# Kernel optimization log

Hardware: AMD Instinct MI355X
Metric: run time of the kernel (lower is better)

## Reference

```python
"""One inference step of a 1-layer hybrid streaming encoder (chunk-causal, CHUNK=64 frames).

Layer: adaLN-modulated RMSNorm -> parallel token mixers on the same normalised input
(A: HGRN2 gated linear recurrence with state expansion; B: chunked attention over own chunk
+ 8 previous chunks with a learned clipped relative-position bias), each branch projected to
D_MODEL, merged by per-channel sigmoid gates from the input, one output projection, gated residual;
then adaLN-modulated RMSNorm -> SwiGLU FFN, gated residual. Final RMSNorm.

Inputs:
  x_prompt (BATCH, SEQ, D_MODEL), x_sample (DEC_BATCH, DEC_SEQ, D_MODEL)
  c_prompt (BATCH, D_MODEL), c_sample (DEC_BATCH, D_MODEL)
  state_hgrn (DEPTH, DEC_BATCH, H_A, DK_A, DV_A)            recurrent matrix state of mixer A
  cache_k, cache_v (DEPTH, DEC_BATCH, min(WINDOW, PAST_LEN), H_B, DH_B)  newest rows of mixer B
  weights (leading DEPTH axis), norm_final (D_MODEL,)
Returns the tuple
  (y_prompt (BATCH, SEQ, D_MODEL),
   y_sample (DEC_BATCH, DEC_SEQ, D_MODEL),
   state_hgrn_prompt (DEPTH, BATCH, H_A, DK_A, DV_A),
   cache_k_prompt, cache_v_prompt (DEPTH, BATCH, min(WINDOW, SEQ), H_B, DH_B),
   state_hgrn_sample (DEPTH, DEC_BATCH, H_A, DK_A, DV_A),
   cache_k_sample, cache_v_sample (DEPTH, DEC_BATCH, DEC_SEQ, H_B, DH_B))
"""
import jax, jax.numpy as jnp
from jax import lax
import numpy as np

D_MODEL = 1024
BATCH = 2
SEQ = 16384
DEPTH = 1
DEC_BATCH = 32
DEC_SEQ = 64
PAST_LEN = 2048

CHUNK = 64
H_A = 4
DK_A = 128
DV_A = 128
K_A = H_A * DK_A
V_A = H_A * DV_A
H_B = 8
DH_B = 64
W_B = H_B * DH_B
N_PAST_CHUNKS = 8
WINDOW = N_PAST_CHUNKS * CHUNK
REL_CLIP = 128
NUM_REL = CHUNK + REL_CLIP
D_FF = -(-8 * D_MODEL // (3 * 256)) * 256
SPLIT_SIZES = [K_A, K_A, V_A, V_A, W_B, W_B, W_B, D_MODEL, D_MODEL]
IN_COLS = int(sum(SPLIT_SIZES))
EPS = 1e-6
NEG = -1e30


def rmsnorm(x, g):
    xf = x.astype(jnp.float32)
    y = xf * lax.rsqrt(jnp.mean(xf * xf, axis=-1, keepdims=True) + EPS) * g.astype(jnp.float32)
    return y.astype(x.dtype)


def hgrn2_recurrence(q, logf, k, v, s0):
    b, l = q.shape[:2]
    c = CHUNK if l % CHUNK == 0 else l
    n = l // c

    def to_chunks(t):
        return t.reshape(b, n, c, *t.shape[2:]).swapaxes(0, 1)

    tri = jnp.tril(jnp.ones((c, c), dtype=bool))

    def step(s, inp):
        qc, lfc, kc, vc = inp
        cum = jnp.cumsum(lfc, axis=1)
        tot = cum[:, -1]
        ref = cum[:, c // 2][:, None]
        a = jnp.einsum('bthk,bshk->bhts', qc * jnp.exp(cum - ref), kc * jnp.exp(ref - cum))
        a = jnp.where(tri, a, 0.0)
        o = (jnp.einsum('bhts,bshv->bthv', a, vc)
             + jnp.einsum('bthk,bhkv->bthv', qc * jnp.exp(cum), s))
        s_new = (jnp.exp(tot)[..., None] * s
                 + jnp.einsum('bshk,bshv->bhkv', kc * jnp.exp(tot[:, None] - cum), vc))
        return s_new, o

    s_fin, o = lax.scan(step, s0, (to_chunks(q), to_chunks(logf), to_chunks(k), to_chunks(v)))
    o = o.swapaxes(0, 1).reshape(b, l, *o.shape[3:])
    return o, s_fin


def band_attention(q, k, v, q_pos, k_pos, rel_bias):
    s = jnp.einsum('bqhd,bkhd->bhqk', q, k).astype(jnp.float32) * (DH_B ** -0.5)
    dist = q_pos[:, None] - k_pos[None, :]
    bias = rel_bias.astype(jnp.float32)[:, jnp.clip(dist, -(CHUNK - 1), REL_CLIP) + (CHUNK - 1)]
    qc = (q_pos // CHUNK)[:, None]
    kc = (k_pos // CHUNK)[None, :]
    mask = (k_pos[None, :] >= 0) & (kc <= qc) & (qc - kc <= N_PAST_CHUNKS)
    s = jnp.where(mask[None, None], s + bias[None], NEG)
    p = jax.nn.softmax(s, axis=-1).astype(v.dtype)
    return jnp.einsum('bhqk,bkhd->bqhd', p, v)


def prompt_band_attention(q, k, v, rel_bias):
    b, l, h, d = q.shape
    n = l // CHUNK
    pad = ((0, 0), (WINDOW, 0), (0, 0), (0, 0))
    kp = jnp.pad(k, pad)
    vp = jnp.pad(v, pad)

    def one_chunk(i):
        start = i * CHUNK
        qc = lax.dynamic_slice_in_dim(q, start, CHUNK, axis=1)
        kc = lax.dynamic_slice_in_dim(kp, start, WINDOW + CHUNK, axis=1)
        vc = lax.dynamic_slice_in_dim(vp, start, WINDOW + CHUNK, axis=1)
        q_pos = start + jnp.arange(CHUNK, dtype=jnp.int32)
        k_pos = start - WINDOW + jnp.arange(WINDOW + CHUNK, dtype=jnp.int32)
        return band_attention(qc, kc, vc, q_pos, k_pos, rel_bias)

    o = lax.map(one_chunk, jnp.arange(n, dtype=jnp.int32))
    return o.swapaxes(0, 1).reshape(b, l, h, d)


def mixer(h, lb, w_in, hgrn_out_norm, w_branch_a, rel_bias, w_branch_b, w_out, s0, kv_cache):
    b, l, _ = h.shape
    p = h @ w_in
    qa, fa, ia, ga, qb, kb, vb, gate_a, gate_b = jnp.split(
        p, list(np.cumsum(SPLIT_SIZES)[:-1]), axis=-1)
    f = lb + (1.0 - lb) * jax.nn.sigmoid(fa.astype(jnp.float32))
    logf = jnp.log(f).reshape(b, l, H_A, DK_A)
    k_a = (1.0 - f).reshape(b, l, H_A, DK_A)
    q_a = jax.nn.silu(qa.astype(jnp.float32)).reshape(b, l, H_A, DK_A)
    v_a = ia.astype(jnp.float32).reshape(b, l, H_A, DV_A)
    o_a, s_fin = hgrn2_recurrence(q_a, logf, k_a, v_a, s0.astype(jnp.float32))
    o_a = o_a * lax.rsqrt(jnp.mean(o_a * o_a, axis=-1, keepdims=True) + EPS)
    o_a = (o_a.reshape(b, l, V_A) * hgrn_out_norm.astype(jnp.float32)).astype(h.dtype)
    y_a = (o_a * jax.nn.silu(ga)) @ w_branch_a
    q_b = qb.reshape(b, l, H_B, DH_B)
    k_b = kb.reshape(b, l, H_B, DH_B)
    v_b = vb.reshape(b, l, H_B, DH_B)
    if kv_cache is None:
        o_b = prompt_band_attention(q_b, k_b, v_b, rel_bias)
        keep = min(WINDOW, l)
        k_rows, v_rows = k_b[:, l - keep:], v_b[:, l - keep:]
    else:
        ck, cv = kv_cache
        w = ck.shape[1]
        q_pos = PAST_LEN + jnp.arange(l, dtype=jnp.int32)
        k_pos = jnp.concatenate([PAST_LEN - w + jnp.arange(w, dtype=jnp.int32), q_pos])
        o_b = band_attention(q_b, jnp.concatenate([ck, k_b], axis=1),
                             jnp.concatenate([cv, v_b], axis=1), q_pos, k_pos, rel_bias)
        k_rows, v_rows = k_b, v_b
    y_b = o_b.reshape(b, l, W_B) @ w_branch_b
    y = (jax.nn.sigmoid(gate_a) * y_a + jax.nn.sigmoid(gate_b) * y_b) @ w_out
    return y, s_fin.astype(h.dtype), k_rows, v_rows


def trunk(x, c, states, caches_k, caches_v, w_ada, b_ada, norm_mix, w_in, hgrn_lb_logits,
          hgrn_out_norm, w_branch_a, rel_bias, w_branch_b, w_out, norm_ffn, w_ffn_in,
          w_ffn_out, norm_final):
    b = x.shape[0]
    lb_all = jnp.cumsum(jax.nn.softmax(hgrn_lb_logits.astype(jnp.float32), axis=0), axis=0)
    new_s, new_k, new_v = [], [], []
    for layer in range(DEPTH):
        mod = jax.nn.silu(c) @ w_ada[layer] + b_ada[layer]
        sh1, sc1, g1, sh2, sc2, g2 = jnp.split(mod[:, None, :], 6, axis=-1)
        h = rmsnorm(x, norm_mix[layer]) * (1.0 + sc1) + sh1
        if states is None:
            s0 = jnp.zeros((b, H_A, DK_A, DV_A), jnp.float32)
            kv = None
        else:
            s0 = states[layer]
            kv = (caches_k[layer], caches_v[layer])
        y, s_fin, k_rows, v_rows = mixer(h, lb_all[layer], w_in[layer], hgrn_out_norm[layer],
                                         w_branch_a[layer], rel_bias[layer], w_branch_b[layer],
                                         w_out[layer], s0, kv)
        x = x + g1 * y
        h = rmsnorm(x, norm_ffn[layer]) * (1.0 + sc2) + sh2
        a, u = jnp.split(h @ w_ffn_in[layer], 2, axis=-1)
        x = x + g2 * ((jax.nn.silu(a) * u) @ w_ffn_out[layer])
        new_s.append(s_fin)
        new_k.append(k_rows)
        new_v.append(v_rows)
    return rmsnorm(x, norm_final), jnp.stack(new_s), jnp.stack(new_k), jnp.stack(new_v)


def setup_inputs(seed: int = 0) -> dict:
    key = jax.random.key(seed)
    ks = jax.random.split(key, 24)
    f32 = jnp.float32

    def nrm(k, shape, scale=1.0):
        return jax.random.normal(k, shape, f32) * scale

    cache_rows = min(WINDOW, PAST_LEN)
    return {
        'x_prompt': nrm(ks[0], (BATCH, SEQ, D_MODEL)),
        'x_sample': nrm(ks[1], (DEC_BATCH, DEC_SEQ, D_MODEL)),
        'c_prompt': nrm(ks[2], (BATCH, D_MODEL)),
        'c_sample': nrm(ks[3], (DEC_BATCH, D_MODEL)),
        'state_hgrn': nrm(ks[4], (DEPTH, DEC_BATCH, H_A, DK_A, DV_A), 0.5),
        'cache_k': nrm(ks[5], (DEPTH, DEC_BATCH, cache_rows, H_B, DH_B)),
        'cache_v': nrm(ks[6], (DEPTH, DEC_BATCH, cache_rows, H_B, DH_B)),
        'w_ada': nrm(ks[7], (DEPTH, D_MODEL, 6 * D_MODEL), 0.5 * D_MODEL ** -0.5),
        'b_ada': nrm(ks[8], (DEPTH, 6 * D_MODEL), 0.02),
        'norm_mix': 1.0 + nrm(ks[9], (DEPTH, D_MODEL), 0.05),
        'w_in': nrm(ks[10], (DEPTH, D_MODEL, IN_COLS), D_MODEL ** -0.5),
        'hgrn_lb_logits': nrm(ks[11], (DEPTH + 1, K_A), 0.1),
        'hgrn_out_norm': 1.0 + nrm(ks[12], (DEPTH, V_A), 0.05),
        'w_branch_a': nrm(ks[13], (DEPTH, V_A, D_MODEL), V_A ** -0.5),
        'rel_bias': nrm(ks[14], (DEPTH, H_B, NUM_REL), 0.5),
        'w_branch_b': nrm(ks[15], (DEPTH, W_B, D_MODEL), W_B ** -0.5),
        'w_out': nrm(ks[16], (DEPTH, D_MODEL, D_MODEL), D_MODEL ** -0.5),
        'norm_ffn': 1.0 + nrm(ks[17], (DEPTH, D_MODEL), 0.05),
        'w_ffn_in': nrm(ks[18], (DEPTH, D_MODEL, 2 * D_FF), D_MODEL ** -0.5),
        'w_ffn_out': nrm(ks[19], (DEPTH, D_FF, D_MODEL), D_FF ** -0.5),
        'norm_final': 1.0 + nrm(ks[20], (D_MODEL,), 0.05),
    }


def reference(x_prompt, x_sample, c_prompt, c_sample, state_hgrn, cache_k, cache_v, w_ada, b_ada,
              norm_mix, w_in, hgrn_lb_logits, hgrn_out_norm, w_branch_a, rel_bias, w_branch_b,
              w_out, norm_ffn, w_ffn_in, w_ffn_out, norm_final):
    y_prompt, s_p, k_p, v_p = trunk(x_prompt, c_prompt, None, None, None, w_ada, b_ada, norm_mix,
                                    w_in, hgrn_lb_logits, hgrn_out_norm, w_branch_a, rel_bias,
                                    w_branch_b, w_out, norm_ffn, w_ffn_in, w_ffn_out, norm_final)
    y_sample, s_s, k_s, v_s = trunk(x_sample, c_sample, state_hgrn, cache_k, cache_v, w_ada, b_ada,
                                    norm_mix, w_in, hgrn_lb_logits, hgrn_out_norm, w_branch_a,
                                    rel_bias, w_branch_b, w_out, norm_ffn, w_ffn_in, w_ffn_out,
                                    norm_final)
    return (y_prompt, y_sample, s_p, k_p, v_p, s_s, k_s, v_s)
```

## Files before the change

kernel.hip:

```cpp
#include <hip/hip_runtime.h>
#include <hip/hip_cooperative_groups.h>
#include <cstdio>
#include <cstdint>
namespace cg = cooperative_groups;
#ifndef PROBE_DUP
#define PROBE_DUP 0
#endif

#define DI __device__ __forceinline__
#define LAS __attribute__((address_space(3)))
typedef unsigned short bf16_t;
typedef short bf16x8 __attribute__((ext_vector_type(8)));
typedef float f32x4 __attribute__((ext_vector_type(4)));
typedef float f32x2 __attribute__((ext_vector_type(2)));
typedef float f32x16 __attribute__((ext_vector_type(16)));
typedef unsigned u32x4 __attribute__((ext_vector_type(4)));
typedef unsigned u32x2 __attribute__((ext_vector_type(2)));
typedef __bf16 bf2_t __attribute__((ext_vector_type(2)));

constexpr int D = 1024, TP = 32768, TS = 2048, T = TP + TS, NCH = T / 64, NBATCH = 34;
constexpr int INC = 5632, FF = 2816;
constexpr float EPS = 1e-6f, LOG2E = 1.4426950408889634f;
constexpr size_t OFF_Y = 0, OFF_SP = (size_t)T * D, OFF_KP = OFF_SP + 131072, OFF_VP = OFF_KP + 524288, OFF_SS = OFF_VP + 524288,
                 OFF_KS = OFF_SS + 2097152, OFF_VS = OFF_KS + 1048576, OUT_TOTAL = OFF_VS + 1048576;
constexpr size_t MiB = 1u << 20;
constexpr size_t WS_MOD = 1 * MiB, WS_DEC = 2 * MiB, WS_SC = 4 * MiB, WS_WADA = 5 * MiB, WS_WIN = 17 * MiB, WS_WAB = 28 * MiB, WS_WO = 30 * MiB,
                 WS_WFI = 32 * MiB, WS_WFO = 43 * MiB, WS_H = 50 * MiB, WS_QOB = 118 * MiB, WS_KA = 186 * MiB, WS_VA = 220 * MiB, WS_GA = 254 * MiB,
                 WS_KB = 288 * MiB, WS_VB = 322 * MiB, WS_CUM = 356 * MiB, WS_SST = 424 * MiB, WS_END = 492 * MiB;
constexpr size_t WS_U = WS_H, WS_M = WS_KA, WS_HID = WS_KA, WS_X1B = WS_QOB, WS_X2B = WS_H;
constexpr size_t WS_BAR = 0, BAR_BYTES = 16384;
constexpr int LDS_BYTES = 140 * 1024, LDS_ST_OFF = 136 * 1024;

struct Params {
    const float *x_prompt, *x_sample, *c_prompt, *c_sample, *state, *cache_k, *cache_v, *w_ada, *b_ada, *norm_mix, *w_in, *lb_logits, *out_norm,
                *w_a, *rel_bias, *w_b, *w_out, *norm_ffn, *w_ffn_in, *w_ffn_out, *norm_final;
    float* out; unsigned char* ws;
};

DI int fresh_tid() { int t = threadIdx.x; asm volatile("" : "+v"(t)); return t; }
DI int launder(int v) { asm volatile("" : "+v"(v)); return v; }
DI unsigned pk2(float a, float b) { f32x2 v = {a, b}; bf2_t r = __builtin_convertvector(v, bf2_t); return __builtin_bit_cast(unsigned, r); }
DI float bflo(unsigned u) { return __uint_as_float(u << 16); }
DI float bfhi(unsigned u) { return __uint_as_float(u & 0xffff0000u); }
DI float bf2f(short s) { return __uint_as_float(((unsigned)(unsigned short)s) << 16); }
DI float sigm(float x) { return __builtin_amdgcn_rcpf(1.f + __expf(-x)); }
DI float silu(float x) { return x * sigm(x); }
DI int batch_of(int r) { return r < TP ? (r >> 14) : 2 + ((r - TP) >> 6); }
DI int crow(int reg, int h) { return (reg & 3) + 8 * (reg >> 2) + 4 * h; }
DI bf16x8 pack8(const f32x16& x, int s) {
    u32x4 p; p.x = pk2(x[8 * s], x[8 * s + 1]); p.y = pk2(x[8 * s + 2], x[8 * s + 3]); p.z = pk2(x[8 * s + 4], x[8 * s + 5]); p.w = pk2(x[8 * s + 6], x[8 * s + 7]);
    return __builtin_bit_cast(bf16x8, p);
}
DI bf16x8 pack8f(const float* v) { u32x4 p; p.x = pk2(v[0], v[1]); p.y = pk2(v[2], v[3]); p.z = pk2(v[4], v[5]); p.w = pk2(v[6], v[7]); return __builtin_bit_cast(bf16x8, p); }
DI bf16x8 ident_frag(int ks, int l31, int hf) {
    const int jj = l31 - 16 * ks - 8 * hf; bf16x8 r;
#pragma unroll
    for (int j = 0; j < 8; ++j) r[j] = (j == jj) ? (short)0x3F80 : (short)0;
    return r;
}
#define MFMA32(a, b, c) __builtin_amdgcn_mfma_f32_32x32x16_bf16((a), (b), (c), 0, 0, 0)
DI f32x16 zero16() { f32x16 z;
#pragma unroll
    for (int i = 0; i < 16; ++i) z[i] = 0.f; return z; }

namespace pg8 {
constexpr int BM = 256, BK = 64, HALF = 128, HTB = HALF * BK * 2, STAGE_BYTES = 8 * HTB, NXCD = 8, WGM = 8;
__host__ __device__ __forceinline__ int lds_byte(int r, int c) { const int st = (r >> 4) * 2 + (c >> 5), rr = r & 15, cc = c & 31, ob = rr * 64 + cc * 2; return st * 1024 + (ob ^ (((ob >> 9) & 1) << 5)); }
__host__ __device__ __forceinline__ void stage_rc(int b, int& R, int& C) { const int st = b / 1024, sb = b % 1024, swz = sb ^ (((sb >> 9) & 1) << 5); R = (st >> 1) * 16 + swz / 64; C = (st & 1) * 32 + (swz % 64) / 2; }
__host__ __device__ __forceinline__ int perm32(int rho) { const int n = rho >> 4, i = rho & 15; return 8 * (i >> 2) + 4 * n + (i & 3); }
struct Unit { int pm, pn; };
struct Gemm { const bf16_t* A; const bf16_t* Bt; int M, N, K; };
struct StaticOrder {
    int nM, nN, nwg, G, c, pm_off;
    __device__ void init(int M, int N, int G_, int c_, int pm_off_ = 0) { nM = M / BM; nN = N / BM; nwg = nM * nN; G = G_; c = c_; pm_off = pm_off_; }
    __device__ bool next(int i, Unit& u) const {
        const long L = (long)i * G + c; if (L >= nwg) return false;
        int wgid = (int)L; { const int q = nwg / NXCD, r = nwg % NXCD, xcd = wgid % NXCD, off = wgid / NXCD; wgid = (xcd < r ? xcd * (q + 1) : r * (q + 1) + (xcd - r) * q) + off; }
        const int nig = WGM * nN, gid = wgid / nig, fm = gid * WGM, gsz = (nM - fm) < WGM ? (nM - fm) : WGM;
        u.pm = pm_off + fm + ((wgid % nig) % gsz); u.pn = (wgid % nig) / gsz; return true;
    }
};
template <class Epi, class Sched, bool ALIGN_EPI = false, bool SP2 = false>
__device__ __forceinline__ void gemm_phase(LAS unsigned char* lds, const Gemm g, const Sched& S, const Epi& E) {
    const int tid = fresh_tid(), wid = __builtin_amdgcn_readfirstlane(tid >> 6), lane = tid & 63, wr = wid >> 2, wc = wid & 3, fr = lane & 15, fq = lane >> 4;
    const int K = g.K, nt = K / BK;
    unsigned voffA[2], voffB[2];
#pragma unroll
    for (int i = 0; i < 2; ++i) { int R, C; stage_rc(tid * 16 + i * 8192, R, C); const int Rb = Epi::PERM ? ((R & ~31) + perm32(R & 31)) : R;
        voffA[i] = (unsigned)(R * K + C) * 2u; voffB[i] = (unsigned)(Rb * K + C) * 2u; }
    const size_t kstep = (size_t)(BK * 2);
    const size_t hstep = (size_t)HALF * K * 2;
    const size_t tstep = 2 * hstep;
    const unsigned ldsw = (unsigned)wid * 1024u;
    const int aoff = lds_byte(wr * 64 + fr, fq * 8), boff = lds_byte(wc * 32 + fr, fq * 8);
#define PG8_SA(b, h) (((b) * 2 + (h)) * HTB)
#define PG8_SB(b, h) ((4 + (b) * 2 + (h)) * HTB)
#define PG8_STAGE(bufoff, gbase, voff) do { _Pragma("unroll") for (int _i = 0; _i < 2; ++_i) \
        __builtin_amdgcn_global_load_lds((const unsigned*)((const char*)(gbase) + (voff)[_i]), (LAS unsigned*)(lds + (bufoff) + ldsw + _i * 8192), 16, 0, 0); } while (0)
#define PG8_LDA(dst, b, h) do { _Pragma("unroll") for (int m = 0; m < 4; ++m) _Pragma("unroll") for (int k = 0; k < 2; ++k) dst[m][k] = *(const LAS bf16x8*)(lds + PG8_SA(b, h) + aoff + m * 2048 + k * 1024); } while (0)
#define PG8_LDB(dst, b, h) do { _Pragma("unroll") for (int n = 0; n < 2; ++n) _Pragma("unroll") for (int k = 0; k < 2; ++k) dst[n][k] = *(const LAS bf16x8*)(lds + PG8_SB(b, h) + boff + n * 2048 + k * 1024); } while (0)
#define PG8_MMA(ai, bj, At, Bt) do { __builtin_amdgcn_s_setprio(1); _Pragma("unroll") for (int m = 0; m < 4; ++m) _Pragma("unroll") for (int n = 0; n < 2; ++n) _Pragma("unroll") for (int k = 0; k < 2; ++k) \
        acc[ai][bj][m][n] = __builtin_amdgcn_mfma_f32_16x16x32_bf16(Bt[n][k], At[m][k], acc[ai][bj][m][n], 0, 0, 0); __builtin_amdgcn_s_setprio(0); } while (0)
#define PG8_WAIT_V(n) asm volatile("s_waitcnt vmcnt(" #n ")" ::: "memory")
#define PG8_WAIT_L(n) asm volatile("s_waitcnt lgkmcnt(" #n ")" ::: "memory")
#define PG8_BAR __builtin_amdgcn_s_barrier()
#define PG8_SCHED __builtin_amdgcn_sched_barrier(0)
    Unit cur, nxt; int ui = 0;
    if (!S.next(0, cur)) return;
    f32x4 acc[2][2][4][2];
#pragma unroll
    for (int a = 0; a < 2; ++a)
#pragma unroll
        for (int b = 0; b < 2; ++b)
#pragma unroll
            for (int m = 0; m < 4; ++m)
#pragma unroll
                for (int n = 0; n < 2; ++n) acc[a][b][m][n] = (f32x4){0.f, 0.f, 0.f, 0.f};
    bf16x8 At[4][2], B0[2][2], B1[2][2];
    const char* cA = (const char*)g.A + (size_t)cur.pm * tstep; const char* cB = (const char*)g.Bt + (size_t)cur.pn * tstep;
    if constexpr (SP2) {
        PG8_STAGE(PG8_SB(0, 0), cB, voffB); PG8_STAGE(PG8_SB(0, 1), cB + hstep, voffB); PG8_STAGE(PG8_SA(0, 0), cA, voffA); PG8_STAGE(PG8_SA(0, 1), cA + hstep, voffA);
        if (wr == 1) PG8_BAR;
        PG8_WAIT_V(2); PG8_BAR;
        PG8_STAGE(PG8_SB(1, 0), cB + kstep, voffB); PG8_STAGE(PG8_SA(1, 0), cA + kstep, voffA); PG8_STAGE(PG8_SB(1, 1), cB + hstep + kstep, voffB);
        PG8_WAIT_V(6); PG8_BAR;
    } else {
        PG8_STAGE(PG8_SB(0, 0), cB, voffB); PG8_STAGE(PG8_SA(0, 0), cA, voffA); PG8_STAGE(PG8_SB(0, 1), cB + hstep, voffB); PG8_STAGE(PG8_SA(0, 1), cA + hstep, voffA);
        if (wr == 1) PG8_BAR;
        PG8_WAIT_V(4); PG8_BAR;
        PG8_STAGE(PG8_SB(1, 0), cB + kstep, voffB); PG8_STAGE(PG8_SA(1, 0), cA + kstep, voffA); PG8_STAGE(PG8_SB(1, 1), cB + hstep + kstep, voffB);
        PG8_WAIT_V(6); PG8_BAR;
    }
    for (;;) {
        const bool has_next = S.next(ui + 1, nxt);
        const char* nA = has_next ? (const char*)g.A + (size_t)nxt.pm * tstep : cA; const char* nB = has_next ? (const char*)g.Bt + (size_t)nxt.pn * tstep : cB;
        for (int t = 0; t < nt; t += 2) {
            if constexpr (Epi::MIDK) { if (t == nt / 2) E.mid(acc, cur, wr, wc, fr, fq); }
            const bool last = (t == nt - 2);
            const char* a1 = cA + (size_t)(t + 1) * kstep;
            const char* a2 = last ? nA : cA + (size_t)(t + 2) * kstep; const char* b2 = last ? nB : cB + (size_t)(t + 2) * kstep;
            const char* a3 = a2 + kstep; const char* b3 = b2 + kstep;
            if constexpr (SP2) {
            PG8_LDB(B0, 0, 0); PG8_LDB(B1, 0, 1); PG8_SCHED; PG8_LDA(At, 0, 0); PG8_STAGE(PG8_SA(1, 1), a1 + hstep, voffA);
            PG8_WAIT_V(8); PG8_WAIT_L(0); PG8_BAR; PG8_MMA(0, 0, At, B0); PG8_MMA(0, 1, At, B1); PG8_BAR; PG8_SCHED;
            PG8_LDA(At, 0, 1); PG8_STAGE(PG8_SB(0, 0), b2, voffB); PG8_STAGE(PG8_SB(0, 1), b2 + hstep, voffB); PG8_STAGE(PG8_SA(0, 0), a2, voffA);
            PG8_WAIT_V(8); PG8_WAIT_L(0); PG8_BAR; PG8_MMA(1, 0, At, B0); PG8_MMA(1, 1, At, B1); PG8_BAR; PG8_SCHED;
            PG8_LDB(B0, 1, 0); PG8_LDB(B1, 1, 1); PG8_SCHED; PG8_LDA(At, 1, 0); PG8_STAGE(PG8_SA(0, 1), a2 + hstep, voffA);
            PG8_WAIT_V(8); PG8_WAIT_L(0); PG8_BAR; PG8_MMA(0, 0, At, B0); PG8_MMA(0, 1, At, B1); PG8_BAR; PG8_SCHED;
            PG8_LDA(At, 1, 1); PG8_STAGE(PG8_SB(1, 0), b3, voffB); PG8_STAGE(PG8_SB(1, 1), b3 + hstep, voffB); PG8_STAGE(PG8_SA(1, 0), a3, voffA);
            PG8_WAIT_V(8); PG8_WAIT_L(0); PG8_BAR; PG8_MMA(1, 0, At, B0); PG8_MMA(1, 1, At, B1); PG8_BAR; PG8_SCHED;
            } else {
            PG8_LDB(B0, 0, 0); PG8_SCHED; PG8_LDA(At, 0, 0); PG8_STAGE(PG8_SA(1, 1), a1 + hstep, voffA);
            PG8_WAIT_L(8); PG8_BAR; PG8_WAIT_L(0); PG8_MMA(0, 0, At, B0); PG8_BAR; PG8_SCHED;
            PG8_LDB(B1, 0, 1); PG8_STAGE(PG8_SB(0, 0), b2, voffB);
            PG8_BAR; PG8_WAIT_L(0); PG8_MMA(0, 1, At, B1); PG8_BAR;
            PG8_LDA(At, 0, 1); PG8_STAGE(PG8_SA(0, 0), a2, voffA);
            PG8_BAR; PG8_WAIT_L(0); PG8_MMA(1, 0, At, B0); PG8_BAR; PG8_SCHED;
            PG8_STAGE(PG8_SB(0, 1), b2 + hstep, voffB);
            PG8_WAIT_V(6); PG8_BAR; PG8_MMA(1, 1, At, B1); PG8_BAR;
            PG8_LDB(B0, 1, 0); PG8_SCHED; PG8_LDA(At, 1, 0); PG8_STAGE(PG8_SA(0, 1), a2 + hstep, voffA);
            PG8_WAIT_L(8); PG8_BAR; PG8_WAIT_L(0); PG8_MMA(0, 0, At, B0); PG8_BAR; PG8_SCHED;
            PG8_LDB(B1, 1, 1); PG8_STAGE(PG8_SB(1, 0), b3, voffB);
            PG8_BAR; PG8_WAIT_L(0); PG8_MMA(0, 1, At, B1); PG8_BAR;
            PG8_LDA(At, 1, 1); PG8_STAGE(PG8_SA(1, 0), a3, voffA);
            PG8_BAR; PG8_WAIT_L(0); PG8_MMA(1, 0, At, B0); PG8_BAR; PG8_SCHED;
            PG8_STAGE(PG8_SB(1, 1), b3 + hstep, voffB);
            PG8_WAIT_V(6); PG8_BAR; PG8_MMA(1, 1, At, B1); PG8_BAR;
            }
// ... 140 lines not shown
    }
};

struct EpiMerge {
    static constexpr bool PERM = true, MIDK = true;
    const bf16_t *SGR, *SGB; bf16_t* Mo;
    DI void mid(Acc& acc, const Unit& u, int wr, int wc, int fr, int fq) const {
        { const int t_ = fresh_tid(); fr = t_ & 15; fq = (t_ >> 4) & 3; }
        const size_t base = (size_t)(u.pm * 256 + wr * 64 + fr) * 1024 + u.pn * 256 + wc * 32 + 8 * fq;
#pragma unroll
        for (int ai = 0; ai < 2; ++ai) { u32x4 a[4][2];
#pragma unroll
            for (int m = 0; m < 4; ++m)
#pragma unroll
                for (int bj = 0; bj < 2; ++bj) a[m][bj] = *(const u32x4*)(SGR + base + (size_t)(ai * 128 + m * 16) * 1024 + bj * 128);
#pragma unroll
            for (int m = 0; m < 4; ++m)
#pragma unroll
                for (int bj = 0; bj < 2; ++bj)
#pragma unroll
                    for (int j = 0; j < 4; ++j) { acc[ai][bj][m][j >> 1][(j & 1) * 2] *= bflo(a[m][bj][j]); acc[ai][bj][m][j >> 1][(j & 1) * 2 + 1] *= bfhi(a[m][bj][j]); }
            __builtin_amdgcn_sched_barrier(0); }
    }
    DI void operator()(Acc& acc, const Unit& u, int wr, int wc, int fr, int fq) const {
        { const int t_ = fresh_tid(); fr = t_ & 15; fq = (t_ >> 4) & 3; }
        const size_t base = (size_t)(u.pm * 256 + wr * 64 + fr) * 1024 + u.pn * 256 + wc * 32 + 8 * fq;
#pragma unroll
        for (int ai = 0; ai < 2; ++ai) { u32x4 b[4][2];
#pragma unroll
            for (int m = 0; m < 4; ++m)
#pragma unroll
                for (int bj = 0; bj < 2; ++bj) b[m][bj] = *(const u32x4*)(SGB + base + (size_t)(ai * 128 + m * 16) * 1024 + bj * 128);
#pragma unroll
            for (int m = 0; m < 4; ++m)
#pragma unroll
                for (int bj = 0; bj < 2; ++bj) { f32x4 v0 = acc[ai][bj][m][0], v1 = acc[ai][bj][m][1]; const u32x4 g = b[m][bj];
                    v0[0] *= bflo(g[0]); v0[1] *= bfhi(g[0]); v0[2] *= bflo(g[1]); v0[3] *= bfhi(g[1]);
                    v1[0] *= bflo(g[2]); v1[1] *= bfhi(g[2]); v1[2] *= bflo(g[3]); v1[3] *= bfhi(g[3]);
                    *(u32x4*)(Mo + base + (size_t)(ai * 128 + m * 16) * 1024 + bj * 128) = pack_row8(v0, v1); }
            __builtin_amdgcn_sched_barrier(0); }
    }
};

template <bool BASE_BF16> struct EpiRes {
    static constexpr bool PERM = true, MIDK = false;
    const float *xp, *xs; const bf16_t* xb; bf16_t* xo; const float* gmod;
    DI void operator()(Acc& acc, const Unit& u, int wr, int wc, int fr, int fq) const {
        { const int t_ = fresh_tid(); fr = t_ & 15; fq = (t_ >> 4) & 3; }
        const int colb = u.pn * 256 + wc * 32 + 8 * fq;
#pragma unroll
        for (int ai = 0; ai < 2; ++ai) { const int r0 = u.pm * 256 + ai * 128 + wr * 64 + fr;
            const float* g = gmod + (size_t)batch_of(r0) * 6144 + colb;
            f32x4 gv[2][2];
#pragma unroll
            for (int bj = 0; bj < 2; ++bj) { gv[bj][0] = *(const f32x4*)(g + bj * 128); gv[bj][1] = *(const f32x4*)(g + bj * 128 + 4); }
            bf16_t* orow = xo + (size_t)r0 * D + colb;
            if constexpr (BASE_BF16) {
                const bf16_t* xr = xb + (size_t)r0 * D + colb; u32x4 xv[4][2];
#pragma unroll
                for (int m = 0; m < 4; ++m)
#pragma unroll
                    for (int bj = 0; bj < 2; ++bj) xv[m][bj] = *(const u32x4*)(xr + (size_t)m * 16 * D + bj * 128);
#pragma unroll
                for (int m = 0; m < 4; ++m)
#pragma unroll
                    for (int bj = 0; bj < 2; ++bj) { const u32x4 x = xv[m][bj]; const f32x4 a0 = acc[ai][bj][m][0] * gv[bj][0], a1 = acc[ai][bj][m][1] * gv[bj][1];
                        f32x4 v0 = {bflo(x[0]) + a0[0], bfhi(x[0]) + a0[1], bflo(x[1]) + a0[2], bfhi(x[1]) + a0[3]}, v1 = {bflo(x[2]) + a1[0], bfhi(x[2]) + a1[1], bflo(x[3]) + a1[2], bfhi(x[3]) + a1[3]};
                        *(u32x4*)(orow + (size_t)m * 16 * D + bj * 128) = pack_row8(v0, v1); }
            } else {
                const float* xr = (r0 < TP ? xp + (size_t)r0 * D : xs + (size_t)(r0 - TP) * D) + colb; f32x4 xv[4][2][2];
#pragma unroll
                for (int m = 0; m < 4; ++m)
#pragma unroll
                    for (int bj = 0; bj < 2; ++bj) { xv[m][bj][0] = *(const f32x4*)(xr + (size_t)m * 16 * D + bj * 128); xv[m][bj][1] = *(const f32x4*)(xr + (size_t)m * 16 * D + bj * 128 + 4); }
#pragma unroll
                for (int m = 0; m < 4; ++m)
#pragma unroll
                    for (int bj = 0; bj < 2; ++bj) *(u32x4*)(orow + (size_t)m * 16 * D + bj * 128) = pack_row8(xv[m][bj][0] + gv[bj][0] * acc[ai][bj][m][0], xv[m][bj][1] + gv[bj][1] * acc[ai][bj][m][1]);
            }
            __builtin_amdgcn_sched_barrier(0); }
    }
};

struct EpiFfnIn {
    static constexpr bool PERM = true, MIDK = false;
    bf16_t* HID;
    DI void operator()(Acc& acc, const Unit& u, int wr, int wc, int fr, int fq) const {
        { const int t_ = fresh_tid(); fr = t_ & 15; fq = (t_ >> 4) & 3; }
        bf16_t* base = HID + (size_t)(u.pm * 256 + wr * 64 + fr) * FF + u.pn * 128 + wc * 32 + 8 * fq;
#pragma unroll
        for (int ai = 0; ai < 2; ++ai)
#pragma unroll
            for (int m = 0; m < 4; ++m) { f32x4 v0, v1;
#pragma unroll
                for (int j = 0; j < 4; ++j) { v0[j] = silu(acc[ai][0][m][0][j]) * acc[ai][1][m][0][j]; v1[j] = silu(acc[ai][0][m][1][j]) * acc[ai][1][m][1][j]; }
                *(u32x4*)(base + (size_t)(ai * 128 + m * 16) * FF) = pack_row8(v0, v1); __builtin_amdgcn_sched_barrier(0); }
    }
};

DI void transpose_item(const float* W, int N, bf16_t* WT, int pitch, int koff, int k0, int n0, int drow0, LAS float* scr, int lane) {
#pragma unroll 8
    for (int i = 0; i < 32; ++i) { const int kk = 2 * i + (lane >> 5); scr[kk * 33 + (lane & 31)] = W[(size_t)(k0 + kk) * N + n0 + (lane & 31)]; }
    asm volatile("s_waitcnt lgkmcnt(0)" ::: "memory");
    const int c = lane & 7;
#pragma unroll
    for (int j = 0; j < 4; ++j) { const int n = (lane >> 3) + 8 * j; const LAS float* s = scr + (8 * c) * 33 + n;
        u32x4 o; o.x = pk2(s[0 * 33], s[1 * 33]); o.y = pk2(s[2 * 33], s[3 * 33]); o.z = pk2(s[4 * 33], s[5 * 33]); o.w = pk2(s[6 * 33], s[7 * 33]);
        *(u32x4*)(WT + (size_t)(drow0 + n) * pitch + koff + k0 + 8 * c) = o; }
    asm volatile("s_waitcnt lgkmcnt(0)" ::: "memory");
}
DI void phase_prep(const Params& p, LAS unsigned char* lds) {
    const int tid = fresh_tid(), lane = tid & 63, wave = __builtin_amdgcn_readfirstlane(tid >> 6);
    LAS float* scr = (LAS float*)(lds + wave * 16384);
    const int gw = blockIdx.x * 8 + wave, NGW = gridDim.x * 8;
    unsigned char* ws = p.ws;
    constexpr int I_ADA = 16 * 192, I_IN = 16 * 176, I_A = 8 * 32, I_O = 16 * 32, I_FI = 16 * 176, I_FO = 44 * 32;
    constexpr int NIT = I_ADA + I_IN + 2 * I_A + I_O + I_FI + I_FO;
    for (int it = gw; it < NIT; it += NGW) {
        int r = it;
        if (r < I_ADA) { const int kb = r / 192, nb = r % 192; transpose_item(p.w_ada, 6144, (bf16_t*)(ws + WS_WADA), 1024, 0, 64 * kb, 32 * nb, 32 * nb, scr, lane); continue; } r -= I_ADA;
        if (r < I_IN) { const int kb = r / 176, nb = r % 176, n0 = 32 * nb; int dr = n0;
            if (n0 >= 3584) { const int j = n0 < 4608 ? n0 - 3584 : n0 - 4608; dr = 3584 + 256 * (j >> 7) + (j & 127) + (n0 < 4608 ? 0 : 128); }
            transpose_item(p.w_in, INC, (bf16_t*)(ws + WS_WIN), 1024, 0, 64 * kb, n0, dr, scr, lane); continue; } r -= I_IN;
        if (r < I_A) { const int kb = r / 32, nb = r % 32; transpose_item(p.w_a, 1024, (bf16_t*)(ws + WS_WAB), 1024, 0, 64 * kb, 32 * nb, 32 * nb, scr, lane); continue; } r -= I_A;
        if (r < I_A) { const int kb = r / 32, nb = r % 32; transpose_item(p.w_b, 1024, (bf16_t*)(ws + WS_WAB), 1024, 512, 64 * kb, 32 * nb, 32 * nb, scr, lane); continue; } r -= I_A;
        if (r < I_O) { const int kb = r / 32, nb = r % 32; transpose_item(p.w_out, 1024, (bf16_t*)(ws + WS_WO), 1024, 0, 64 * kb, 32 * nb, 32 * nb, scr, lane); continue; } r -= I_O;
        if (r < I_FI) { const int kb = r / 176, nb = r % 176; const int n0 = 32 * nb; const int j0 = n0 < FF ? n0 : n0 - FF;
            transpose_item(p.w_ffn_in, INC, (bf16_t*)(ws + WS_WFI), 1024, 0, 64 * kb, n0, 256 * (j0 >> 7) + (j0 & 127) + (n0 < FF ? 0 : 128), scr, lane); continue; } r -= I_FI;
        { const int kb = r / 32, nb = r % 32; transpose_item(p.w_ffn_out, 1024, (bf16_t*)(ws + WS_WFO), FF, 0, 64 * kb, 32 * nb, 32 * nb, scr, lane); }
    }
    bf16_t* SC = (bf16_t*)(ws + WS_SC);
    for (int i = blockIdx.x * 512 + tid; i < 256 * 1024 / 2; i += gridDim.x * 512) { const int row = (2 * i) >> 10, col = (2 * i) & 1023; float a = 0.f, b = 0.f;
        if (row < NBATCH) { const float* c = row < 2 ? p.c_prompt + row * D : p.c_sample + (row - 2) * D; a = silu(c[col]); b = silu(c[col + 1]); }
        ((unsigned*)SC)[i] = pk2(a, b); }
}

DI float wave_sum(float v) {
#pragma unroll
    for (int o = 1; o < 64; o <<= 1) v += __shfl_xor(v, o);
    return v;
}
DI void phase_norm_mod(const float* xp, const float* xs, const float* nw, const float* mod, int sh_off, int sc_off, bf16_t* H) {
    const int tid = fresh_tid(), lane = tid & 63, wave = __builtin_amdgcn_readfirstlane(tid >> 6);
    const int gw = blockIdx.x * 8 + wave, NGW = gridDim.x * 8;
    for (int r = gw; r < T; r += NGW) {
        const float* xr = r < TP ? xp + (size_t)r * D : xs + (size_t)(r - TP) * D; const float* mb = mod + (size_t)batch_of(r) * 6144;
        f32x4 v[4]; float s = 0.f;
#pragma unroll
        for (int j = 0; j < 4; ++j) { v[j] = *(const f32x4*)(xr + 4 * lane + 256 * j); s += (v[j][0] * v[j][0] + v[j][1] * v[j][1]) + (v[j][2] * v[j][2] + v[j][3] * v[j][3]); }
        const float rstd = __builtin_amdgcn_rsqf(wave_sum(s) * (1.f / D) + EPS);
#pragma unroll
        for (int j = 0; j < 4; ++j) { const int col = 4 * lane + 256 * j; const f32x4 w = *(const f32x4*)(nw + col), sc = *(const f32x4*)(mb + sc_off + col), sh = *(const f32x4*)(mb + sh_off + col);
            const f32x4 h = v[j] * rstd * w * (sc + 1.f) + sh; u32x2 o; o.x = pk2(h[0], h[1]); o.y = pk2(h[2], h[3]);
            *(u32x2*)(H + (size_t)r * D + col) = o; }
    }
}
DI void phase_norm_mod_b(const bf16_t* xb, const float* nw, const float* mod, int sh_off, int sc_off, bf16_t* H, int r_lo = 0, int r_hi = T, int b_lo = 0) {
    const int tid = fresh_tid(), lane = tid & 63, wave = __builtin_amdgcn_readfirstlane(tid >> 6);
    const int gw = ((int)blockIdx.x - b_lo) * 8 + wave, NGW = ((int)gridDim.x - b_lo) * 8;
    for (int r = r_lo + gw; r < r_hi; r += NGW) {
        const bf16_t* xr = xb + (size_t)r * D; const float* mb = mod + (size_t)batch_of(r) * 6144;
        float v[2][8]; float s = 0.f;
#pragma unroll
        for (int j = 0; j < 2; ++j) { const u32x4 x = *(const u32x4*)(xr + 8 * lane + 512 * j);
#pragma unroll
            for (int i = 0; i < 4; ++i) { v[j][2 * i] = bflo(x[i]); v[j][2 * i + 1] = bfhi(x[i]); s += v[j][2 * i] * v[j][2 * i] + v[j][2 * i + 1] * v[j][2 * i + 1]; } }
        const float rstd = __builtin_amdgcn_rsqf(wave_sum(s) * (1.f / D) + EPS);
#pragma unroll
        for (int j = 0; j < 2; ++j) { const int col = 8 * lane + 512 * j; f32x4 h[2];
#pragma unroll
            for (int q = 0; q < 2; ++q) { const f32x4 w = *(const f32x4*)(nw + col + 4 * q), sc = *(const f32x4*)(mb + sc_off + col + 4 * q), sh = *(const f32x4*)(mb + sh_off + col + 4 * q);
                const f32x4 x = {v[j][4 * q], v[j][4 * q + 1], v[j][4 * q + 2], v[j][4 * q + 3]}; h[q] = x * rstd * w * (sc + 1.f) + sh; }
            *(u32x4*)(H + (size_t)r * D + col) = pack_row8(h[0], h[1]); }
    }
}
DI void phase_final_norm(const bf16_t* xb, float* y, const float* nw, int r_lo = 0, int r_hi = T, int b_lo = 0) {
    const int tid = fresh_tid(), lane = tid & 63, wave = __builtin_amdgcn_readfirstlane(tid >> 6);
    const int gw = ((int)blockIdx.x - b_lo) * 8 + wave, NGW = ((int)gridDim.x - b_lo) * 8;
    for (int r = r_lo + gw; r < r_hi; r += NGW) { const bf16_t* xr = xb + (size_t)r * D; float* yr = y + (size_t)r * D;
        float v[2][8]; float s = 0.f;
#pragma unroll
        for (int j = 0; j < 2; ++j) { const u32x4 x = *(const u32x4*)(xr + 8 * lane + 512 * j);
#pragma unroll
            for (int i = 0; i < 4; ++i) { v[j][2 * i] = bflo(x[i]); v[j][2 * i + 1] = bfhi(x[i]); s += v[j][2 * i] * v[j][2 * i] + v[j][2 * i + 1] * v[j][2 * i + 1]; } }
        const float rstd = __builtin_amdgcn_rsqf(wave_sum(s) * (1.f / D) + EPS);
#pragma unroll
        for (int j = 0; j < 2; ++j) { const int col = 8 * lane + 512 * j;
#pragma unroll
            for (int q = 0; q < 2; ++q) { const f32x4 x = {v[j][4 * q], v[j][4 * q + 1], v[j][4 * q + 2], v[j][4 * q + 3]}; *(f32x4*)(yr + col + 4 * q) = x * rstd * *(const f32x4*)(nw + col + 4 * q); } }
    }
}

DI void hgrn_u_item(const Params& p, int item, int lane) {
    const int c = item >> 5, rem = item & 31, h = rem >> 3, kt = (rem >> 1) & 3, vh = rem & 1, l31 = lane & 31, hf = lane >> 5;
    const float* CUM = (const float*)(p.ws + WS_CUM); const bf16_t* KA = (const bf16_t*)(p.ws + WS_KA); const bf16_t* VA = (const bf16_t*)(p.ws + WS_VA); bf16_t* U = (bf16_t*)(p.ws + WS_U);
    const int kcol = h * 128 + 32 * kt + l31;
    const float tot = CUM[(size_t)(c * 64 + 63) * 512 + kcol];
    bf16x8 kdf[2][2];
#pragma unroll
    for (int st = 0; st < 2; ++st) { f32x16 kd;
#pragma unroll
        for (int r = 0; r < 16; ++r) { const size_t idx = (size_t)(c * 64 + 32 * st + crow(r, hf)) * 512 + kcol; kd[r] = bf2f((short)KA[idx]) * __expf(tot - CUM[idx]); }
        kdf[st][0] = pack8(kd, 0); kdf[st][1] = pack8(kd, 1); }
    const bf16x8 id0 = ident_frag(0, l31, hf), id1 = ident_frag(1, l31, hf);
#pragma unroll
    for (int vtl = 0; vtl < 2; ++vtl) { const int vt = 2 * vh + vtl; f32x16 dacc = zero16();
#pragma unroll
        for (int st = 0; st < 2; ++st) { const bf16_t* vp = VA + (size_t)(c * 64 + 32 * st + l31) * 512 + h * 128 + 32 * vt + 8 * hf;
            f32x16 vx = zero16(); vx = MFMA32(*(const bf16x8*)vp, id0, vx); vx = MFMA32(*(const bf16x8*)(vp + 16), id1, vx);
            dacc = MFMA32(kdf[st][0], pack8(vx, 0), dacc); dacc = MFMA32(kdf[st][1], pack8(vx, 1), dacc); }
        bf16_t* up = U + ((size_t)(c * 4 + h) * 128 + 32 * vt + l31) * 128 + 32 * kt + 4 * hf;
#pragma unroll
        for (int g = 0; g < 4; ++g) { u32x2 o; o.x = pk2(dacc[4 * g], dacc[4 * g + 1]); o.y = pk2(dacc[4 * g + 2], dacc[4 * g + 3]); *(u32x2*)(up + 8 * g) = o; }
    }
}

DI void scan_prompt_item(const Params& p, int item, int lane) {
    const int bh = item >> 5, vq = item & 31, b = bh >> 2, h = bh & 3, kg = lane & 31, vv = lane >> 5;
    const float* __restrict__ DEC = (const float*)(p.ws + WS_DEC); const bf16_t* __restrict__ U = (const bf16_t*)(p.ws + WS_U); bf16_t* __restrict__ SST = (bf16_t*)(p.ws + WS_SST);
    f32x4 S0 = {0.f, 0.f, 0.f, 0.f}, S1 = {0.f, 0.f, 0.f, 0.f};
    const int v0 = 4 * vq + vv, v1 = v0 + 2;
#pragma unroll 16
    for (int n = 0; n < 256; ++n) { const int c = b * 256 + n;
        const f32x4 d = *(const f32x4*)(DEC + (size_t)c * 512 + h * 128 + 4 * kg);
        const size_t o0 = ((size_t)(c * 4 + h) * 128 + v0) * 128 + 4 * kg, o1 = ((size_t)(c * 4 + h) * 128 + v1) * 128 + 4 * kg;
        const u32x2 u0 = *(const u32x2*)(U + o0), u1 = *(const u32x2*)(U + o1);
        u32x2 s; s.x = pk2(S0[0], S0[1]); s.y = pk2(S0[2], S0[3]); *(u32x2*)(SST + o0) = s;
        s.x = pk2(S1[0], S1[1]); s.y = pk2(S1[2], S1[3]); *(u32x2*)(SST + o1) = s;
        S0[0] = d[0] * S0[0] + bflo(u0.x); S0[1] = d[1] * S0[1] + bfhi(u0.x); S0[2] = d[2] * S0[2] + bflo(u0.y); S0[3] = d[3] * S0[3] + bfhi(u0.y);
        S1[0] = d[0] * S1[0] + bflo(u1.x); S1[1] = d[1] * S1[1] + bfhi(u1.x); S1[2] = d[2] * S1[2] + bflo(u1.y); S1[3] = d[3] * S1[3] + bfhi(u1.y);
    }
    float* sp = p.out + OFF_SP + ((size_t)bh * 128 + 4 * kg) * 128;
#pragma unroll
    for (int i = 0; i < 4; ++i) { sp[(size_t)i * 128 + v0] = S0[i]; sp[(size_t)i * 128 + v1] = S1[i]; }
}
DI void scan_sample_item(const Params& p, int item, int lane) {
    const int bh = item >> 5, vq = item & 31, bs = bh >> 2, h = bh & 3, kg = lane & 31, vv = lane >> 5, c = 512 + bs;
    const float* DEC = (const float*)(p.ws + WS_DEC); const bf16_t* U = (const bf16_t*)(p.ws + WS_U); bf16_t* SST = (bf16_t*)(p.ws + WS_SST);
    const f32x4 d = *(const f32x4*)(DEC + (size_t)c * 512 + h * 128 + 4 * kg);
    const float* s0 = p.state + ((size_t)bh * 128 + 4 * kg) * 128; float* so = p.out + OFF_SS + ((size_t)bh * 128 + 4 * kg) * 128;
#pragma unroll
    for (int e = 0; e < 2; ++e) { const int v = 4 * vq + 2 * e + vv; const size_t o = ((size_t)(c * 4 + h) * 128 + v) * 128 + 4 * kg;
        const u32x2 u = *(const u32x2*)(U + o); f32x4 S;
#pragma unroll
        for (int i = 0; i < 4; ++i) S[i] = s0[(size_t)i * 128 + v];
        u32x2 s; s.x = pk2(S[0], S[1]); s.y = pk2(S[2], S[3]); *(u32x2*)(SST + o) = s;
        so[v] = d[0] * S[0] + bflo(u.x); so[128 + v] = d[1] * S[1] + bfhi(u.x); so[256 + v] = d[2] * S[2] + bflo(u.y); so[384 + v] = d[3] * S[3] + bfhi(u.y); }
}

DI void attn_item(const Params& p, int item, int lane, const LAS float* biasl, bf16_t* obase = nullptr, int opitch = 1024) {
    const int c = item >> 4, h = (item >> 1) & 7, qh = item & 1, l31 = lane & 31, hf = lane >> 5;
    bf16_t* qptr = (bf16_t*)(p.ws + WS_QOB) + (size_t)(c * 64 + qh * 32 + l31) * 1024 + 512 + h * 64;
    const bf16_t* KB = (const bf16_t*)(p.ws + WS_KB); const bf16_t* VB = (const bf16_t*)(p.ws + WS_VB);
    bf16x8 qf[4];
#pragma unroll
    for (int ks = 0; ks < 4; ++ks) qf[ks] = *(const bf16x8*)(qptr + 16 * ks + 8 * hf);
    const bf16x8 id0 = ident_frag(0, l31, hf), id1 = ident_frag(1, l31, hf);
    const LAS float* bl = biasl + h * 192;
    f32x16 OT0 = zero16(), OT1 = zero16(); float mrun = -1e30f, lsum = 0.f;
    int ntile, ncache, db0; size_t krow_first;
    if (c < 512) { const int n = c & 255, j0 = n < 8 ? n : 8; ntile = 2 * (j0 + 1); ncache = 0; db0 = 64 * j0 + 32 * qh; krow_first = (size_t)(c - j0) * 64; }
    else { ntile = 18; ncache = 16; db0 = 512 + 32 * qh; krow_first = (size_t)c * 64 - 512; }
    const int bs = c - 512;
    u32x4 nk[4], nv[4], nk2[4], nv2[4];
#define ATT_LOAD(i_) do { if ((i_) < ncache) { \
            const float* kp_ = p.cache_k + ((size_t)(bs * 512 + 32 * (i_) + l31) * 8 + h) * 64 + 8 * hf; const float* vp_ = p.cache_v + ((size_t)(bs * 512 + 32 * (i_) + l31) * 8 + h) * 64 + 8 * hf; \
            _Pragma("unroll") for (int ks = 0; ks < 4; ++ks) { nk[ks] = *(const u32x4*)(kp_ + 16 * ks); nk2[ks] = *(const u32x4*)(kp_ + 16 * ks + 4); nv[ks] = *(const u32x4*)(vp_ + 16 * ks); nv2[ks] = *(const u32x4*)(vp_ + 16 * ks + 4); } \
        } else { const size_t ro_ = (krow_first + 32 * (i_) + l31) * 512 + h * 64 + 8 * hf; \
            _Pragma("unroll") for (int ks = 0; ks < 4; ++ks) { nk[ks] = *(const u32x4*)(KB + ro_ + 16 * ks); nv[ks] = *(const u32x4*)(VB + ro_ + 16 * ks); } } } while (0)
    ATT_LOAD(0);
    for (int i = 0; i < ntile; ++i) {
        bf16x8 kf[4], vf[2][2];
// ... 179 lines not shown
    GRID_BAR();
    phase_norm_mod(p.x_prompt, p.x_sample, p.norm_mix, MOD, 0, 1024, H);
#if PROBE_DUP == 1
    GRID_BAR(); phase_norm_mod(p.x_prompt, p.x_sample, p.norm_mix, MOD, 0, 1024, H);
#endif
#if PROBE_DUP == 10
    GRID_BAR(); GRID_BAR(); GRID_BAR(); GRID_BAR(); GRID_BAR(); GRID_BAR(); GRID_BAR(); GRID_BAR(); GRID_BAR(); GRID_BAR();
#endif
    GRID_BAR();
    { pg8::Gemm g{H, (const bf16_t*)(ws + WS_WIN), T, INC, 1024}; pg8::StaticOrder S; S.init(T, INC, G, bx);
      EpiIn E{(bf16_t*)(ws + WS_QOB), (bf16_t*)(ws + WS_KA), (bf16_t*)(ws + WS_VA), (bf16_t*)(ws + WS_GA), (bf16_t*)(ws + WS_KB), (bf16_t*)(ws + WS_VB),
              (bf16_t*)(p.out), (bf16_t*)(p.out) + (size_t)T * 1024, (float*)(ws + WS_CUM), (float*)(ws + WS_DEC), p.lb_logits, p.out};
      pg8::gemm_phase<EpiIn, pg8::StaticOrder, true, true>(lds, g, S, E);
#if PROBE_DUP == 2
      GRID_BAR(); pg8::gemm_phase<EpiIn, pg8::StaticOrder, true, true>(lds, g, S, E);
#endif
    }
    GRID_BAR();
    { const int tid = fresh_tid(), lane = tid & 63, wave = __builtin_amdgcn_readfirstlane(tid >> 6);
      for (int it = wave * G + bx; it < NCH * 32; it += 8 * G) hgrn_u_item(p, it, lane);
#if PROBE_DUP == 3
      for (int it = wave * G + bx; it < NCH * 32; it += 8 * G) hgrn_u_item(p, it, lane);
#endif
    }
    GRID_BAR();
    {
        const int tid = fresh_tid(), lane = tid & 63, wave = __builtin_amdgcn_readfirstlane(tid >> 6);
        LAS float* biasl = (LAS float*)lds;
        for (int i = tid; i < 8 * 192; i += 512) biasl[i] = p.rel_bias[i] * LOG2E;
        __syncthreads();
#if PROBE_DUP == 4
        if (wave != 0) { const int gw = (wave - 1) * G + bx, NGW = 7 * G; for (int it = gw; it < NCH * 16; it += NGW) attn_item(p, it, lane, biasl, (bf16_t*)(ws + WS_SST), 512); }
        GRID_BAR();
#endif
#if PROBE_DUP == 41
        if (wave == 0) { for (int it = bx; it < 256; it += G) scan_prompt_item(p, it, lane); }
        GRID_BAR();
#endif
        if (wave == 0) { for (int it = bx; it < 256; it += G) scan_prompt_item(p, it, lane); }
        else {
            const int gw = (wave - 1) * G + bx, NGW = 7 * G;
            for (int it = gw; it < 4096; it += NGW) scan_sample_item(p, it, lane);
            for (int it = gw; it < NCH * 16; it += NGW) attn_item(p, it, lane, biasl);
        }
    }
    GRID_BAR();
    { const int tid = fresh_tid(), lane = tid & 63, wave = __builtin_amdgcn_readfirstlane(tid >> 6);
#if PROBE_DUP == 5
      for (int it = wave * G + bx; it < NCH * 8; it += 8 * G) hgrn_out_item(p, it, lane, (bf16_t*)(ws + WS_U));
      GRID_BAR();
#endif
      for (int it = wave * G + bx; it < NCH * 8; it += 8 * G) hgrn_out_item(p, it, lane); }
    GRID_BAR();
    { pg8::Gemm g{(const bf16_t*)(ws + WS_QOB), (const bf16_t*)(ws + WS_WAB), T, 1024, 1024}; pg8::StaticOrder S; S.init(T, 1024, G, bx);
      EpiMerge E{(const bf16_t*)(p.out), (const bf16_t*)(p.out) + (size_t)T * 1024, (bf16_t*)(ws + WS_M)};
      pg8::gemm_phase<EpiMerge, pg8::StaticOrder, true, true>(lds, g, S, E); }
    GRID_BAR();
    const bool split_ps = G >= 64;
    { pg8::Gemm g{(const bf16_t*)(ws + WS_M), (const bf16_t*)(ws + WS_WO), T, 1024, 1024}; EpiRes<false> E{p.x_prompt, p.x_sample, nullptr, (bf16_t*)(ws + WS_X1B), MOD + 2048};
      if (split_ps) {
        { pg8::StaticOrder S; S.init(TP, 1024, G, bx); pg8::gemm_phase<EpiRes<false>, pg8::StaticOrder, true, true>(lds, g, S, E); }
        GRID_BAR();
        if (bx < 32) { pg8::StaticOrder S; S.init(TS, 1024, 32, bx, TP / 256); pg8::gemm_phase<EpiRes<false>, pg8::StaticOrder, true, true>(lds, g, S, E); }
        else phase_norm_mod_b((const bf16_t*)(ws + WS_X1B), p.norm_ffn, MOD, 3072, 4096, H, 0, TP, 32);
        GRID_BAR();
        phase_norm_mod_b((const bf16_t*)(ws + WS_X1B), p.norm_ffn, MOD, 3072, 4096, H, TP, T, 0);
      } else {
        pg8::StaticOrder S; S.init(T, 1024, G, bx); pg8::gemm_phase<EpiRes<false>, pg8::StaticOrder, true, true>(lds, g, S, E);
        GRID_BAR();
        phase_norm_mod_b((const bf16_t*)(ws + WS_X1B), p.norm_ffn, MOD, 3072, 4096, H);
      } }
    GRID_BAR();
    { pg8::Gemm g{H, (const bf16_t*)(ws + WS_WFI), T, INC, 1024}; pg8::StaticOrder S; S.init(T, INC, G, bx);
      EpiFfnIn E{(bf16_t*)(ws + WS_HID)}; pg8::gemm_phase<EpiFfnIn, pg8::StaticOrder, true, true>(lds, g, S, E);
#if PROBE_DUP == 9
      GRID_BAR(); pg8::gemm_phase<EpiFfnIn, pg8::StaticOrder, true, true>(lds, g, S, E);
#endif
    }
    GRID_BAR();
    { pg8::Gemm g{(const bf16_t*)(ws + WS_HID), (const bf16_t*)(ws + WS_WFO), T, 1024, FF}; EpiRes<true> E{nullptr, nullptr, (const bf16_t*)(ws + WS_X1B), (bf16_t*)(ws + WS_X2B), MOD + 5120};
      if (split_ps) {
        { pg8::StaticOrder S; S.init(TP, 1024, G, bx); pg8::gemm_phase<EpiRes<true>, pg8::StaticOrder, true, true>(lds, g, S, E); }
        GRID_BAR();
        if (bx < 32) { pg8::StaticOrder S; S.init(TS, 1024, 32, bx, TP / 256); pg8::gemm_phase<EpiRes<true>, pg8::StaticOrder, true, true>(lds, g, S, E); }
        else phase_final_norm((const bf16_t*)(ws + WS_X2B), p.out, p.norm_final, 0, TP, 32);
        GRID_BAR();
        phase_final_norm((const bf16_t*)(ws + WS_X2B), p.out, p.norm_final, TP, T, 0);
      } else {
        pg8::StaticOrder S; S.init(T, 1024, G, bx); pg8::gemm_phase<EpiRes<true>, pg8::StaticOrder, true, true>(lds, g, S, E);
        GRID_BAR();
        phase_final_norm((const bf16_t*)(ws + WS_X2B), p.out, p.norm_final);
      } }
}

extern "C" void kernel_launch(void* const* d_in, const int* in_sizes, int n_in, void* d_out, int out_size, void* d_ws, size_t ws_size, hipStream_t stream) {
    static int grid = 0;
    if (grid == 0) {
        if (n_in != 21 || (size_t)out_size != OUT_TOTAL || ws_size < WS_END) { fprintf(stderr, "kernel_launch: unexpected sizes n_in %d out %d ws %zu\n", n_in, out_size, ws_size); grid = -1; return; }
        int dev = 0, cus = 0, per = 0;
        (void)hipGetDevice(&dev); (void)hipDeviceGetAttribute(&cus, hipDeviceAttributeMultiprocessorCount, dev);
        (void)hipFuncSetAttribute((const void*)fwd_megakernel, hipFuncAttributeMaxDynamicSharedMemorySize, LDS_BYTES);
        (void)hipOccupancyMaxActiveBlocksPerMultiprocessor(&per, (const void*)fwd_megakernel, 512, LDS_BYTES);
        if (per < 1) per = 1;
        grid = cus * per; fprintf(stderr, "kernel_launch: grid %d (cus %d x %d)\n", grid, cus, per);
    }
    if (grid < 0) return;
    if (hipMemsetAsync((char*)d_ws + WS_BAR, 0, BAR_BYTES, stream) != hipSuccess) { fprintf(stderr, "kernel_launch: memset failed\n"); return; }
    Params p{};
    const float** f = (const float**)&p;
    for (int i = 0; i < 21; ++i) f[i] = (const float*)d_in[i];
    p.out = (float*)d_out; p.ws = (unsigned char*)d_ws;
    void* args[] = {&p};
    hipError_t e = hipLaunchCooperativeKernel((const void*)fwd_megakernel, dim3(grid), dim3(512), args, LDS_BYTES, stream);
    if (e != hipSuccess) fprintf(stderr, "cooperative launch failed: %s (grid %d)\n", hipGetErrorString(e), grid);
}
```

Measured before the change: 1.870 ms.

## Split-K the sample-row FFN-out GEMM across 64 blocks with fused reduction in final norm

The tail FFN-out GEMM for the 2048 sample rows previously ran on only 32 workgroups while the rest did the prompt final norm. It is now split along K into two halves over 64 workgroups, each writing fp32 partials to workspace. The final norm for sample rows sums both partials, applies the gated residual and normalises. This shortens the serial tail of the persistent kernel, at the cost of extra fp32 partial traffic and fewer blocks left for the prompt final norm.

```diff
diff --git a/kernel.hip b/kernel.hip
--- a/kernel.hip
+++ b/kernel.hip
@@ -69,7 +69,7 @@
 __host__ __device__ __forceinline__ void stage_rc(int b, int& R, int& C) { const int st = b / 1024, sb = b % 1024, swz = sb ^ (((sb >> 9) & 1) << 5); R = (st >> 1) * 16 + swz / 64; C = (st & 1) * 32 + (swz % 64) / 2; }
 __host__ __device__ __forceinline__ int perm32(int rho) { const int n = rho >> 4, i = rho & 15; return 8 * (i >> 2) + 4 * n + (i & 3); }
 struct Unit { int pm, pn; };
-struct Gemm { const bf16_t* A; const bf16_t* Bt; int M, N, K; };
+struct Gemm { const bf16_t* A; const bf16_t* Bt; int M, N, K, ld; };
 struct StaticOrder {
     int nM, nN, nwg, G, c, pm_off;
     __device__ void init(int M, int N, int G_, int c_, int pm_off_ = 0) { nM = M / BM; nN = N / BM; nwg = nM * nN; G = G_; c = c_; pm_off = pm_off_; }
@@ -83,7 +83,7 @@
 template <class Epi, class Sched, bool ALIGN_EPI = false, bool SP2 = false>
 __device__ __forceinline__ void gemm_phase(LAS unsigned char* lds, const Gemm g, const Sched& S, const Epi& E) {
     const int tid = fresh_tid(), wid = __builtin_amdgcn_readfirstlane(tid >> 6), lane = tid & 63, wr = wid >> 2, wc = wid & 3, fr = lane & 15, fq = lane >> 4;
-    const int K = g.K, nt = K / BK;
+    const int K = g.ld ? g.ld : g.K, nt = g.K / BK;
     unsigned voffA[2], voffB[2];
 #pragma unroll
     for (int i = 0; i < 2; ++i) { int R, C; stage_rc(tid * 16 + i * 8192, R, C); const int Rb = Epi::PERM ? ((R & ~31) + perm32(R & 31)) : R;
@@ -390,6 +390,23 @@
     }
 };
 
+struct EpiPart {
+    static constexpr bool PERM = false, MIDK = false;
+    float* part; int row0;
+    DI void operator()(Acc& acc, const Unit& u, int wr, int wc, int fr, int fq) const {
+        { const int t_ = fresh_tid(); fr = t_ & 15; fq = (t_ >> 4) & 3; }
+#pragma unroll
+        for (int ai = 0; ai < 2; ++ai)
+#pragma unroll
+            for (int m = 0; m < 4; ++m) { float* prow = part + (size_t)(u.pm * 256 + ai * 128 + wr * 64 + m * 16 + fr - row0) * D + u.pn * 256 + wc * 32 + 4 * fq;
+#pragma unroll
+                for (int bj = 0; bj < 2; ++bj)
+#pragma unroll
+                    for (int n = 0; n < 2; ++n) *(f32x4*)(prow + bj * 128 + n * 16) = acc[ai][bj][m][n];
+                __builtin_amdgcn_sched_barrier(0); }
+    }
+};
+
 struct EpiFfnIn {
     static constexpr bool PERM = true, MIDK = false;
     bf16_t* HID;
@@ -496,6 +513,22 @@
         for (int j = 0; j < 2; ++j) { const int col = 8 * lane + 512 * j;
 #pragma unroll
             for (int q = 0; q < 2; ++q) { const f32x4 x = {v[j][4 * q], v[j][4 * q + 1], v[j][4 * q + 2], v[j][4 * q + 3]}; *(f32x4*)(yr + col + 4 * q) = x * rstd * *(const f32x4*)(nw + col + 4 * q); } }
+    }
+}
+
+DI void phase_final_norm_parts(const bf16_t* x1b, const float* part0, const float* part1, const float* g2mod, float* y, const float* nw) {
+    const int tid = fresh_tid(), lane = tid & 63, wave = __builtin_amdgcn_readfirstlane(tid >> 6);
+    const int gw = blockIdx.x * 8 + wave, NGW = gridDim.x * 8;
+    for (int r = TP + gw; r < T; r += NGW) { const float* gb = g2mod + (size_t)batch_of(r) * 6144; const size_t po = (size_t)(r - TP) * D;
+        f32x4 v[4]; float s = 0.f;
+#pragma unroll
+        for (int j = 0; j < 4; ++j) { const int col = 4 * lane + 256 * j; const u32x2 xb = *(const u32x2*)(x1b + (size_t)r * D + col);
+            const f32x4 x = {bflo(xb.x), bfhi(xb.x), bflo(xb.y), bfhi(xb.y)};
+            v[j] = x + *(const f32x4*)(gb + col) * (*(const f32x4*)(part0 + po + col) + *(const f32x4*)(part1 + po + col));
+            s += (v[j][0] * v[j][0] + v[j][1] * v[j][1]) + (v[j][2] * v[j][2] + v[j][3] * v[j][3]); }
+        const float rstd = __builtin_amdgcn_rsqf(wave_sum(s) * (1.f / D) + EPS);
+#pragma unroll
+        for (int j = 0; j < 4; ++j) { const int col = 4 * lane + 256 * j; *(f32x4*)(y + (size_t)r * D + col) = v[j] * rstd * *(const f32x4*)(nw + col); }
     }
 }
 
@@ -841,10 +874,12 @@
       if (split_ps) {
         { pg8::StaticOrder S; S.init(TP, 1024, G, bx); pg8::gemm_phase<EpiRes<true>, pg8::StaticOrder, true, true>(lds, g, S, E); }
         GRID_BAR();
-        if (bx < 32) { pg8::StaticOrder S; S.init(TS, 1024, 32, bx, TP / 256); pg8::gemm_phase<EpiRes<true>, pg8::StaticOrder, true, true>(lds, g, S, E); }
-        else phase_final_norm((const bf16_t*)(ws + WS_X2B), p.out, p.norm_final, 0, TP, 32);
+        float* PART = (float*)(ws + WS_CUM + 20 * MiB);
+        if (bx < 64) { const int ks = bx >> 5; pg8::Gemm gs{(const bf16_t*)(ws + WS_HID) + ks * (FF / 2), (const bf16_t*)(ws + WS_WFO) + ks * (FF / 2), T, 1024, FF / 2, FF};
+            pg8::StaticOrder S; S.init(TS, 1024, 32, bx & 31, TP / 256); EpiPart EP{PART + (size_t)ks * TS * D, TP}; pg8::gemm_phase<EpiPart, pg8::StaticOrder, true, true>(lds, gs, S, EP); }
+        else phase_final_norm((const bf16_t*)(ws + WS_X2B), p.out, p.norm_final, 0, TP, 64);
         GRID_BAR();
-        phase_final_norm((const bf16_t*)(ws + WS_X2B), p.out, p.norm_final, TP, T, 0);
+        phase_final_norm_parts((const bf16_t*)(ws + WS_X1B), PART, PART + (size_t)TS * D, MOD + 5120, p.out, p.norm_final);
       } else {
         pg8::StaticOrder S; S.init(T, 1024, G, bx); pg8::gemm_phase<EpiRes<true>, pg8::StaticOrder, true, true>(lds, g, S, E);
         GRID_BAR();
```

Measured after the change: 1.840 ms. No clear change (-1.6%).
